# Performance work log

Measured on AMD Instinct MI355X. Metric: run time of the kernel, lower is better.

The kernel has to match this reference:

```python
"""Two-layer interleaved hybrid decoder trunk (post-norm, DeepNorm residual scaling).

Layer i uses token mixer (i mod 2): layer 0 = multi-head latent attention (MLA, DeepSeek-V3 style,
low-rank compressed q / kv latents plus a decoupled rotary key shared across heads), layer 1 =
MoBA block-sparse attention (256-position key blocks, per-query top-3 fully-past blocks chosen by
q . mean(k_block), plus the query's own block with a causal mask, keys/values gathered). Every
mixer is followed by a dense SwiGLU FFN. Each sub-layer: x <- LayerNorm(alpha * x + f(x)).

Inputs:  x (BATCH, SEQ, D_MODEL) float32 plus per-layer stacked weights.
Output:  (BATCH, SEQ, D_MODEL).
"""
import jax, jax.numpy as jnp
from jax import lax

D_MODEL = 1024
BATCH = 1
SEQ = 16384
DEPTH = 2

N_MIXERS = 2
ROPE_THETA = 500000.0
Q_BLOCK = 128
NEG_INF = -1e30
LN_EPS = 1e-5
RMS_EPS = 1e-6
MLA_HEADS = 8
MLA_Q_RANK = 384
MLA_KV_RANK = 256
MLA_NOPE_DIM = 128
MLA_ROPE_DIM = 64
MLA_V_DIM = 128
MLA_QK_DIM = MLA_NOPE_DIM + MLA_ROPE_DIM
MOBA_HEADS = 8
MOBA_HEAD_DIM = D_MODEL // MOBA_HEADS
MOBA_ROT_DIM = MOBA_HEAD_DIM // 4
MOBA_BLOCK = 256
MOBA_TOPK = 3
MOBA_Q_CHUNK = 32
D_FF = -(-(8 * D_MODEL) // (3 * 256)) * 256
DEEPNORM_ALPHA = (2 * DEPTH) ** 0.25
DEEPNORM_BETA = (8 * DEPTH) ** -0.25
N_MLA_LAYERS = (DEPTH + 1) // 2
N_MOBA_LAYERS = DEPTH // 2


def layer_norm(x, g, b):
    xf = x.astype(jnp.float32)
    mu = xf.mean(-1, keepdims=True)
    var = jnp.square(xf - mu).mean(-1, keepdims=True)
    return ((xf - mu) * lax.rsqrt(var + LN_EPS) * g + b).astype(x.dtype)


def rms_norm(x, g):
    xf = x.astype(jnp.float32)
    return (xf * lax.rsqrt(jnp.square(xf).mean(-1, keepdims=True) + RMS_EPS) * g).astype(x.dtype)


def rotary_tables(seq_len, rot_dim):
    inv_freq = ROPE_THETA ** (-jnp.arange(0, rot_dim, 2, dtype=jnp.float32) / rot_dim)
    ang = jnp.arange(seq_len, dtype=jnp.float32)[:, None] * inv_freq[None, :]
    return jnp.cos(ang), jnp.sin(ang)


def apply_rope(x, cos, sin):
    x1, x2 = jnp.split(x, 2, axis=-1)
    out = jnp.concatenate([x1 * cos - x2 * sin, x2 * cos + x1 * sin], axis=-1)
    return out.astype(x.dtype)


def partial_rope(x, cos, sin):
    return jnp.concatenate([apply_rope(x[..., :MOBA_ROT_DIM], cos, sin), x[..., MOBA_ROT_DIM:]], axis=-1)


def mla_mixer(x, cos, sin, w_dqkv, q_norm, w_uq, kv_norm, w_ukv, w_o):
    B, S, _ = x.shape
    H = MLA_HEADS
    lat = x @ w_dqkv
    c_q, c_kv, k_rope = jnp.split(lat, [MLA_Q_RANK, MLA_Q_RANK + MLA_KV_RANK], axis=-1)
    q = (rms_norm(c_q, q_norm) @ w_uq).reshape(B, S, H, MLA_QK_DIM).transpose(0, 2, 1, 3)
    q_nope = q[..., :MLA_NOPE_DIM]
    q_rope = apply_rope(q[..., MLA_NOPE_DIM:], cos, sin)
    k_rope = apply_rope(k_rope, cos, sin)
    kv = (rms_norm(c_kv, kv_norm) @ w_ukv).reshape(B, S, H, MLA_NOPE_DIM + MLA_V_DIM).transpose(0, 2, 1, 3)
    k_nope, v = kv[..., :MLA_NOPE_DIM], kv[..., MLA_NOPE_DIM:]
    scale = MLA_QK_DIM ** -0.5
    kpos = jnp.arange(S)

    def attend_block(i):
        start = i * Q_BLOCK
        qn = lax.dynamic_slice_in_dim(q_nope, start, Q_BLOCK, axis=2)
        qr = lax.dynamic_slice_in_dim(q_rope, start, Q_BLOCK, axis=2)
        s = (jnp.einsum('bhqd,bhkd->bhqk', qn, k_nope)
             + jnp.einsum('bhqr,bkr->bhqk', qr, k_rope)).astype(jnp.float32) * scale
        qpos = start + jnp.arange(Q_BLOCK)
        s = jnp.where(kpos[None, :] <= qpos[:, None], s, NEG_INF)
        p = jax.nn.softmax(s, axis=-1).astype(v.dtype)
        return jnp.einsum('bhqk,bhkv->bhqv', p, v)

    out = lax.map(attend_block, jnp.arange(S // Q_BLOCK))
    out = out.transpose(1, 0, 3, 2, 4).reshape(B, S, H * MLA_V_DIM)
    return out @ w_o


def moba_mixer(x, cos, sin, w_qkv, w_o):
    B, S, _ = x.shape
    H, Dh = MOBA_HEADS, MOBA_HEAD_DIM
    qkv = (x @ w_qkv).reshape(B, S, 3, H, Dh).transpose(2, 0, 3, 1, 4)
    q = partial_rope(qkv[0], cos, sin)
    k = partial_rope(qkv[1], cos, sin)
    v = qkv[2]
    nb = max(-(-S // MOBA_BLOCK), MOBA_TOPK)
    pad = nb * MOBA_BLOCK - S
    k_blocks = jnp.pad(k, ((0, 0), (0, 0), (0, pad), (0, 0))).reshape(B, H, nb, MOBA_BLOCK, Dh)
    v_blocks = jnp.pad(v, ((0, 0), (0, 0), (0, pad), (0, 0))).reshape(B, H, nb, MOBA_BLOCK, Dh)
    k_mean = k_blocks.astype(jnp.float32).mean(axis=3).astype(k.dtype)
    scale = Dh ** -0.5
    bi = jnp.arange(B)[:, None, None, None]
    hi = jnp.arange(H)[None, :, None, None]
    blk_ids = jnp.arange(nb)
    offs = jnp.arange(MOBA_BLOCK)
    n_sel = MOBA_TOPK * MOBA_BLOCK

    def attend_chunk(i):
        start = i * MOBA_Q_CHUNK
        qc = lax.dynamic_slice_in_dim(q, start, MOBA_Q_CHUNK, axis=2)
        qpos = start + jnp.arange(MOBA_Q_CHUNK)
        own = start // MOBA_BLOCK
        gate = jnp.einsum('bhqd,bhnd->bhqn', qc, k_mean).astype(jnp.float32)
        gate = jnp.where(blk_ids < own, gate, NEG_INF)
        _, sel = lax.top_k(gate, MOBA_TOPK)
        sel_valid = sel < own
        k_sel = k_blocks[bi, hi, sel]
        v_sel = v_blocks[bi, hi, sel]
        s_sel = jnp.einsum('bhqd,bhqnkd->bhqnk', qc, k_sel).astype(jnp.float32) * scale
        s_sel = jnp.where(sel_valid[..., None], s_sel, NEG_INF).reshape(B, H, MOBA_Q_CHUNK, n_sel)
        k_own = lax.dynamic_index_in_dim(k_blocks, own, axis=2, keepdims=False)
        v_own = lax.dynamic_index_in_dim(v_blocks, own, axis=2, keepdims=False)
        s_own = jnp.einsum('bhqd,bhkd->bhqk', qc, k_own).astype(jnp.float32) * scale
        kpos = own * MOBA_BLOCK + offs
        s_own = jnp.where(kpos[None, :] <= qpos[:, None], s_own, NEG_INF)
        p = jax.nn.softmax(jnp.concatenate([s_sel, s_own], axis=-1), axis=-1).astype(v.dtype)
        p_sel = p[..., :n_sel].reshape(B, H, MOBA_Q_CHUNK, MOBA_TOPK, MOBA_BLOCK)
        p_own = p[..., n_sel:]
        return (jnp.einsum('bhqnk,bhqnkd->bhqd', p_sel, v_sel)
                + jnp.einsum('bhqk,bhkd->bhqd', p_own, v_own))

    out = lax.map(attend_chunk, jnp.arange(S // MOBA_Q_CHUNK))
    out = out.transpose(1, 0, 3, 2, 4).reshape(B, S, H * Dh)
    return out @ w_o


def swiglu(x, w_in, w_out):
    g, u = jnp.split(x @ w_in, 2, axis=-1)
    return (jax.nn.silu(g) * u) @ w_out


def setup_inputs(seed: int = 0) -> dict:
    key = jax.random.key(seed)
    ks = jax.random.split(key, 20)
    nrm = lambda k, shape, fan_in, gain=1.0: jax.random.normal(k, shape, jnp.float32) * (fan_in ** -0.5) * gain
    gain_vec = lambda k, shape: 1.0 + 0.02 * jax.random.normal(k, shape, jnp.float32)
    Lm, Lb, L = N_MLA_LAYERS, N_MOBA_LAYERS, DEPTH
    return {
        "x": jax.random.normal(ks[0], (BATCH, SEQ, D_MODEL), jnp.float32),
        "mla_w_dqkv": nrm(ks[1], (Lm, D_MODEL, MLA_Q_RANK + MLA_KV_RANK + MLA_ROPE_DIM), D_MODEL),
        "mla_q_norm": gain_vec(ks[2], (Lm, MLA_Q_RANK)),
        "mla_w_uq": nrm(ks[3], (Lm, MLA_Q_RANK, MLA_HEADS * MLA_QK_DIM), MLA_Q_RANK),
        "mla_kv_norm": gain_vec(ks[4], (Lm, MLA_KV_RANK)),
        "mla_w_ukv": nrm(ks[5], (Lm, MLA_KV_RANK, MLA_HEADS * (MLA_NOPE_DIM + MLA_V_DIM)), MLA_KV_RANK),
        "mla_w_o": nrm(ks[6], (Lm, MLA_HEADS * MLA_V_DIM, D_MODEL), MLA_HEADS * MLA_V_DIM, DEEPNORM_BETA),
        "moba_w_qkv": nrm(ks[7], (Lb, D_MODEL, 3 * MOBA_HEADS * MOBA_HEAD_DIM), D_MODEL),
        "moba_w_o": nrm(ks[8], (Lb, MOBA_HEADS * MOBA_HEAD_DIM, D_MODEL), MOBA_HEADS * MOBA_HEAD_DIM, DEEPNORM_BETA),
        "ffn_w_in": nrm(ks[9], (L, D_MODEL, 2 * D_FF), D_MODEL),
        "ffn_w_out": nrm(ks[10], (L, D_FF, D_MODEL), D_FF, DEEPNORM_BETA),
        "ln_mix_g": gain_vec(ks[11], (L, D_MODEL)),
        "ln_mix_b": 0.02 * jax.random.normal(ks[12], (L, D_MODEL), jnp.float32),
        "ln_ffn_g": gain_vec(ks[13], (L, D_MODEL)),
        "ln_ffn_b": 0.02 * jax.random.normal(ks[14], (L, D_MODEL), jnp.float32),
    }


def reference(x, mla_w_dqkv, mla_q_norm, mla_w_uq, mla_kv_norm, mla_w_ukv, mla_w_o,
              moba_w_qkv, moba_w_o, ffn_w_in, ffn_w_out, ln_mix_g, ln_mix_b, ln_ffn_g, ln_ffn_b):
    S = x.shape[1]
    cos_mla, sin_mla = rotary_tables(S, MLA_ROPE_DIM)
    cos_moba, sin_moba = rotary_tables(S, MOBA_ROT_DIM)
    for i in range(DEPTH):
        j = i // N_MIXERS
        if i % N_MIXERS == 0:
            h = mla_mixer(x, cos_mla, sin_mla, mla_w_dqkv[j], mla_q_norm[j], mla_w_uq[j],
                          mla_kv_norm[j], mla_w_ukv[j], mla_w_o[j])
        else:
            h = moba_mixer(x, cos_moba, sin_moba, moba_w_qkv[j], moba_w_o[j])
        x = layer_norm(DEEPNORM_ALPHA * x + h, ln_mix_g[i], ln_mix_b[i])
        x = layer_norm(DEEPNORM_ALPHA * x + swiglu(x, ffn_w_in[i], ffn_w_out[i]), ln_ffn_g[i], ln_ffn_b[i])
    return x
```

## Files before the change

kernel.hip:

```cpp
#include <hip/hip_runtime.h>
#include <hip/hip_cooperative_groups.h>
#include <cstdint>
#include <cstdio>
namespace cg = cooperative_groups;

#ifndef MK_MULTI
#define MK_MULTI 0
#endif
#define PROBE_MASK 0u

#define DI __device__ __forceinline__
typedef unsigned short bf16_t;
typedef short bf16x8 __attribute__((ext_vector_type(8)));
typedef short s16x4 __attribute__((ext_vector_type(4)));
typedef float f32x4 __attribute__((ext_vector_type(4)));
typedef float f32x16 __attribute__((ext_vector_type(16)));
typedef unsigned u32x4 __attribute__((ext_vector_type(4)));
typedef unsigned u32x2 __attribute__((ext_vector_type(2)));

constexpr int S = 16384, DM = 1024, DFF = 2816;
constexpr int NTHR = 512;
constexpr size_t MiB = 1u << 20;
constexpr size_t WS_CTL = 0;
constexpr size_t WS_COSM = 1 * MiB, WS_SINM = 3 * MiB;
// ... 56 lines not shown
                tile[kk * 65 + nn] = v;
            }
        }
        __syncthreads();
        {
            const int kk = (tid & 31) * 2;
#pragma unroll
            for (int i = 0; i < 4; ++i) {
                const int nn = (tid >> 5) + 16 * i;
                *(unsigned*)(Wt + (size_t)(n0 + nn) * K + k0 + kk) = cvtpk(tile[kk * 65 + nn], tile[(kk + 1) * 65 + nn]);
            }
        }
    }
}

DI void prep_phase(const Params& P) {
    unsigned char* ws = P.ws;
    const int tid = threadIdx.x;
    const size_t gt = (size_t)blockIdx.x * NTHR + tid, gs = (size_t)gridDim.x * NTHR;
    {
        const float* x = P.in[0]; bf16_t* xb = (bf16_t*)(ws + WS_XB);
        for (size_t i = gt; i < (size_t)S * DM / 8; i += gs) {
            const f32x4 a = *(const f32x4*)(x + i * 8), b = *(const f32x4*)(x + i * 8 + 4);
            u32x4 w = {cvtpk(a[0], a[1]), cvtpk(a[2], a[3]), cvtpk(b[0], b[1]), cvtpk(b[2], b[3])};
            *(u32x4*)(xb + i * 8) = w;
        }
    }
    {
        float* cm = (float*)(ws + WS_COSM); float* sm = (float*)(ws + WS_SINM); float* cb = (float*)(ws + WS_COSB); float* sb = (float*)(ws + WS_SINB);
        for (size_t i = gt; i < (size_t)S * 32; i += gs) {
            const int pos = (int)(i >> 5), f = (int)(i & 31);
            const double rev = (double)pos * kInvFreq[f] * 0.15915494309189535;
            const float fr = (float)(rev - floor(rev));
            const float c = __builtin_amdgcn_cosf(fr), s = __builtin_amdgcn_sinf(fr);
            cm[i] = c; sm[i] = s;
            if ((f & 1) == 0) { cb[pos * 16 + (f >> 1)] = c; sb[pos * 16 + (f >> 1)] = s; }
        }
    }
    wtrans(P.in[1], 1024, 704, (bf16_t*)(ws + WS_W0_DQKV), 768, 1, nullptr);
    wtrans(P.in[3], 384, 1536, (bf16_t*)(ws + WS_W0_UQ), 1536, 2, P.in[2]);
    wtrans(P.in[5], 256, 2048, (bf16_t*)(ws + WS_W0_UKV), 2048, 0, P.in[4]);
    wtrans(P.in[6], 1024, 1024, (bf16_t*)(ws + WS_W0_O), 1024, 0, nullptr);
    wtrans(P.in[7], 1024, 3072, (bf16_t*)(ws + WS_W1_QKV), 3072, 3, nullptr);
    wtrans(P.in[8], 1024, 1024, (bf16_t*)(ws + WS_W1_O), 1024, 0, nullptr);
    wtrans(P.in[9], 1024, 2 * DFF, (bf16_t*)(ws + WS_W0_IN), 2 * DFF, 4, nullptr);
    wtrans(P.in[9] + (size_t)1024 * 2 * DFF, 1024, 2 * DFF, (bf16_t*)(ws + WS_W1_IN), 2 * DFF, 4, nullptr);
    wtrans(P.in[10], DFF, 1024, (bf16_t*)(ws + WS_W0_OUT), 1024, 0, nullptr);
    wtrans(P.in[10] + (size_t)DFF * 1024, DFF, 1024, (bf16_t*)(ws + WS_W1_OUT), 1024, 0, nullptr);
}

DI void ln_phase(const float* __restrict__ Y, const float* __restrict__ g, const float* __restrict__ b, float* __restrict__ XF, bf16_t* __restrict__ XBo) {
    const int tid = threadIdx.x, wave = tid >> 6, lane = tid & 63;
    for (int row = blockIdx.x * 8 + wave; row < S; row += gridDim.x * 8) {
        const f32x4* yr = (const f32x4*)(Y + (size_t)row * DM);
        f32x4 v[4];
#pragma unroll
        for (int i = 0; i < 4; ++i) v[i] = yr[lane + 64 * i];
        float s = 0.f;
#pragma unroll
        for (int i = 0; i < 4; ++i) s += (v[i][0] + v[i][1]) + (v[i][2] + v[i][3]);
        s = wave_sum(s);
        const float mean = s * (1.0f / DM);
        float q = 0.f;
#pragma unroll
        for (int i = 0; i < 4; ++i) { const f32x4 d = v[i] - mean; q += (d[0] * d[0] + d[1] * d[1]) + (d[2] * d[2] + d[3] * d[3]); }
        q = wave_sum(q);
        const float rstd = rsqrtf(q * (1.0f / DM) + 1e-5f);
#pragma unroll
        for (int i = 0; i < 4; ++i) {
            const int col = (lane + 64 * i) * 4;
            const f32x4 gg = *(const f32x4*)(g + col), bb = *(const f32x4*)(b + col);
            const f32x4 o = (v[i] - mean) * rstd * gg + bb;
            *(f32x4*)(XF + (size_t)row * DM + col) = o;
            if (XBo) { u32x2 w = {cvtpk(o[0], o[1]), cvtpk(o[2], o[3])}; *(u32x2*)(XBo + (size_t)row * DM + col) = w; }
        }
    }
}

constexpr int BM = 256, BK = 64, HALF = 128, HT = HALF * BK, NXCD = 8, WGM = 8;
DI int lds_byte(int r, int c) { int st = (r >> 4) * 2 + (c >> 5), rr = r & 15, cc = c & 31, ob = rr * 64 + cc * 2; return st * 1024 + (ob ^ (((ob >> 9) & 1) << 5)); }
DI void stage_rc(int b, int& R, int& C) { int st = b / 1024, sb = b % 1024, swz = sb ^ (((sb >> 9) & 1) << 5); R = (st >> 1) * 16 + swz / 64; C = (st & 1) * 32 + (swz % 64) / 2; }

#define LAS __attribute__((address_space(3)))
template <class Epi>
DI void gemm_tile(const bf16_t* __restrict__ A, int lda, const bf16_t* __restrict__ Bt, int K, int pm, int pn, const Epi& epi) {
    LAS unsigned char* lds = (LAS unsigned char*)g_lds;
    constexpr int HTB = HT * 2;
#define SA(b, h) (((b) * 2 + (h)) * HTB)
#define SB(b, h) ((4 + (b) * 2 + (h)) * HTB)
#define STAGE(bufoff, gbase, voff) do { _Pragma("unroll") for (int _i = 0; _i < 2; ++_i) \
        __builtin_amdgcn_global_load_lds((const unsigned*)((const char*)(gbase) + (voff)[_i]), (LAS unsigned*)(lds + (bufoff) + ldsw + _i * 8192), 16, 0, 0); } while (0)
#define LDA(dst, b, h) do { _Pragma("unroll") for (int m = 0; m < 4; ++m) _Pragma("unroll") for (int k = 0; k < 2; ++k) dst[m][k] = *(const LAS bf16x8*)(lds + SA(b, h) + aoff + m * 2048 + k * 1024); } while (0)
#define LDB(dst, b, h) do { _Pragma("unroll") for (int n = 0; n < 2; ++n) _Pragma("unroll") for (int k = 0; k < 2; ++k) dst[n][k] = *(const LAS bf16x8*)(lds + SB(b, h) + boff + n * 2048 + k * 1024); } while (0)
#define MMA(ai, bj, At_, Bt_) do { __builtin_amdgcn_s_setprio(1); \
    _Pragma("unroll") for (int m = 0; m < 4; ++m) _Pragma("unroll") for (int n = 0; n < 2; ++n) _Pragma("unroll") for (int k = 0; k < 2; ++k) \
      acc[ai][bj][m][n] = __builtin_amdgcn_mfma_f32_16x16x32_bf16(Bt_[n][k], At_[m][k], acc[ai][bj][m][n], 0, 0, 0); \
    __builtin_amdgcn_s_setprio(0); } while (0)
#define WAIT_V(n) asm volatile("s_waitcnt vmcnt(" #n ")" ::: "memory")
#define WAIT_L(n) asm volatile("s_waitcnt lgkmcnt(" #n ")" ::: "memory")
#define BAR __builtin_amdgcn_s_barrier()
#define SCHED __builtin_amdgcn_sched_barrier(0)
    __syncthreads();
    epi.pre(pm);
    int tid = threadIdx.x; asm volatile("" : "+v"(tid));
    const int wid = __builtin_amdgcn_readfirstlane(tid >> 6), lane = tid & 63, wr = wid >> 2, wc = wid & 3, fr = lane & 15, fq = lane >> 4;
    unsigned voffA[2], voffB[2];
#pragma unroll
    for (int i = 0; i < 2; ++i) { int R, C; stage_rc(tid * 16 + i * 8192, R, C); voffA[i] = (unsigned)(R * lda + C) * 2u; voffB[i] = (unsigned)(R * K + C) * 2u; }
    const size_t kstep = (size_t)(BK * 2), hA = (size_t)HALF * lda * 2, hB = (size_t)HALF * K * 2;
    const unsigned ldsw = (unsigned)wid * 1024u;
    const int aoff = lds_byte(wr * 64 + fr, fq * 8), boff = lds_byte(wc * 32 + fr, fq * 8);
    const char* cA = (const char*)A + (size_t)pm * 2 * hA; const char* cB = (const char*)Bt + (size_t)pn * 2 * hB;
    f32x4 acc[2][2][4][2];
#pragma unroll
    for (int a = 0; a < 2; ++a)
#pragma unroll
        for (int b = 0; b < 2; ++b)
#pragma unroll
            for (int m = 0; m < 4; ++m)
#pragma unroll
                for (int n = 0; n < 2; ++n) acc[a][b][m][n] = (f32x4){0.f, 0.f, 0.f, 0.f};
    bf16x8 At[4][2], B0[2][2], B1[2][2];
    const int nt = K / BK;
    STAGE(SB(0, 0), cB, voffB); STAGE(SA(0, 0), cA, voffA); STAGE(SB(0, 1), cB + hB, voffB); STAGE(SA(0, 1), cA + hA, voffA);
    if (wr == 1) BAR;
    WAIT_V(4); BAR;
    STAGE(SB(1, 0), cB + kstep, voffB); STAGE(SA(1, 0), cA + kstep, voffA); STAGE(SB(1, 1), cB + hB + kstep, voffB);
    WAIT_V(6); BAR;
    for (int t = 0; t < nt - 2; t += 2) {
        const char* a1 = cA + (size_t)(t + 1) * kstep;
        const char* a2 = cA + (size_t)(t + 2) * kstep; const char* b2 = cB + (size_t)(t + 2) * kstep;
        const char* a3 = a2 + kstep; const char* b3 = b2 + kstep;
        LDB(B0, 0, 0); SCHED; LDA(At, 0, 0); STAGE(SA(1, 1), a1 + hA, voffA);
        WAIT_L(8); BAR; WAIT_L(0); MMA(0, 0, At, B0); BAR; SCHED;
        LDB(B1, 0, 1); STAGE(SB(0, 0), b2, voffB);
        BAR; WAIT_L(0); MMA(0, 1, At, B1); BAR;
        LDA(At, 0, 1); STAGE(SA(0, 0), a2, voffA);
        BAR; WAIT_L(0); MMA(1, 0, At, B0); BAR; SCHED;
        STAGE(SB(0, 1), b2 + hB, voffB);
        WAIT_V(6); BAR; MMA(1, 1, At, B1); BAR;
        LDB(B0, 1, 0); SCHED; LDA(At, 1, 0); STAGE(SA(0, 1), a2 + hA, voffA);
        WAIT_L(8); BAR; WAIT_L(0); MMA(0, 0, At, B0); BAR; SCHED;
        LDB(B1, 1, 1); STAGE(SB(1, 0), b3, voffB);
        BAR; WAIT_L(0); MMA(0, 1, At, B1); BAR;
        LDA(At, 1, 1); STAGE(SA(1, 0), a3, voffA);
        BAR; WAIT_L(0); MMA(1, 0, At, B0); BAR; SCHED;
        STAGE(SB(1, 1), b3 + hB, voffB);
        WAIT_V(6); BAR; MMA(1, 1, At, B1); BAR;
    }
    { LDB(B0, 0, 0); LDA(At, 0, 0); STAGE(SA(1, 1), cA + (size_t)(nt - 1) * kstep + hA, voffA);
      BAR; WAIT_L(0); MMA(0, 0, At, B0); BAR;
      LDB(B1, 0, 1); BAR; WAIT_L(0); MMA(0, 1, At, B1); BAR;
      LDA(At, 0, 1); WAIT_V(4); BAR; WAIT_L(0); MMA(1, 0, At, B0); MMA(1, 1, At, B1); BAR; }
    { LDB(B0, 1, 0); LDA(At, 1, 0); WAIT_V(2); BAR; WAIT_L(0); MMA(0, 0, At, B0); BAR;
      LDB(B1, 1, 1); WAIT_V(0); BAR; WAIT_L(0); MMA(0, 1, At, B1); BAR;
      LDA(At, 1, 1); BAR; WAIT_L(0); MMA(1, 0, At, B0); MMA(1, 1, At, B1); BAR; }
    if (wr == 0) BAR;
    epi(acc, pm, pn, wr, wc, fr, fq);
#undef SA
#undef SB
#undef STAGE
#undef LDA
#undef LDB
#undef MMA
}

template <class Epi>
DI void gemm_phase(const bf16_t* A, int lda, const bf16_t* Bt, int K, int nM, int nN, const Epi& epi, int cshift = 0) {
    const int nwg = nM * nN, G = gridDim.x;
    const int c = ((int)blockIdx.x + cshift) % G;
    for (int i = 0;; ++i) {
        const long L = (long)i * G + c; if (L >= nwg) break;
        int wgid = (int)L;
        { const int q = nwg / NXCD, r = nwg % NXCD, xcd = wgid % NXCD, off = wgid / NXCD; wgid = (xcd < r ? xcd * (q + 1) : r * (q + 1) + (xcd - r) * q) + off; }
        const int nig = WGM * nN, gid = wgid / nig, fm = gid * WGM, gsz = (nM - fm) < WGM ? (nM - fm) : WGM;
        const int pm = fm + ((wgid % nig) % gsz), pn = (wgid % nig) / gsz;
        gemm_tile<Epi>(A, lda, Bt, K, pm, pn, epi);
    }
}

#define EPI_LOOP_BEGIN \
    _Pragma("unroll") for (int ai = 0; ai < 2; ++ai) _Pragma("unroll") for (int m = 0; m < 4; ++m) { \
        const int rl = ai * HALF + wr * 64 + m * 16 + fr; const int row = pm * BM + rl; (void)rl; \
        _Pragma("unroll") for (int bj = 0; bj < 2; ++bj) _Pragma("unroll") for (int n = 0; n < 2; ++n) { \
            const int col = pn * BM + bj * HALF + wc * 32 + n * 16 + fq * 4; f32x4 v = acc[ai][bj][m][n];
#define EPI_LOOP_END } }

DI void st_bf4(bf16_t* p, f32x4 v) { u32x2 w = {cvtpk(v[0], v[1]), cvtpk(v[2], v[3])}; *(u32x2*)p = w; }
DI f32x4 rope4(f32x4 v, const float* ct, const float* st) {
    const float c0 = ct[0], s0 = st[0], c1 = ct[1], s1 = st[1];
    return (f32x4){v[0] * c0 - v[1] * s0, v[1] * c0 + v[0] * s0, v[2] * c1 - v[3] * s1, v[3] * c1 + v[2] * s1};
}

struct EpiLat {
    bf16_t* LAT; bf16_t* KR; const float* cosM; const float* sinM;
    DI void pre(int) const {}
    DI void operator()(const f32x4 (&acc)[2][2][4][2], int pm, int pn, int wr, int wc, int fr, int fq) const {
        EPI_LOOP_BEGIN
            if (col < 640) st_bf4(LAT + (size_t)row * 640 + col, v);
            else if (col < 704) { const int i0 = (col - 640) >> 1; st_bf4(KR + (size_t)row * 64 + (col - 640), rope4(v, cosM + row * 32 + i0, sinM + row * 32 + i0)); }
        EPI_LOOP_END
    }
};
constexpr float QSCALE_A = 0.10411754627697264f;
constexpr float QSCALE_B = 0.12751743082459868f;
template <int KK> DI void rs_pre(const bf16_t* A, int lda, int pm) {
    float* rs = (float*)(g_lds + 131072);
    int tid = threadIdx.x; asm volatile("" : "+v"(tid));
    const int row = tid >> 1, half = tid & 1;
    const bf16_t* p = A + (size_t)(pm * BM + row) * lda + half * (KK / 2);
    float ss = 0.f;
#pragma unroll 4
    for (int i = 0; i < KK / 16; ++i) {
        const bf16x8 v = *(const bf16x8*)(p + i * 8);
#pragma unroll
        for (int j = 0; j < 8; ++j) { const float f = bf2f((unsigned short)v[j]); ss += f * f; }
    }
    ss += __shfl_xor(ss, 1);
    if (!half) rs[row] = rsqrtf(ss * (1.0f / KK) + 1e-6f);
}
struct EpiQ {
    const bf16_t* A; bf16_t* Q; const float* cosM; const float* sinM;
    DI void pre(int pm) const { rs_pre<384>(A, 640, pm); }
    DI void operator()(const f32x4 (&acc)[2][2][4][2], int pm, int pn, int wr, int wc, int fr, int fq) const {
        const float* rs = (const float*)(g_lds + 131072);
        EPI_LOOP_BEGIN
            v = v * (rs[rl] * QSCALE_A);
            const int c = col % 192;
            if (c >= 128) { const int i0 = (c - 128) >> 1; v = rope4(v, cosM + row * 32 + i0, sinM + row * 32 + i0); }
            st_bf4(Q + (size_t)row * 1536 + col, v);
        EPI_LOOP_END
    }
};
struct EpiKV {
    const bf16_t* A; bf16_t* KV;
    DI void pre(int pm) const { rs_pre<256>(A, 640, pm); }
    DI void operator()(const f32x4 (&acc)[2][2][4][2], int pm, int pn, int wr, int wc, int fr, int fq) const {
        const float* rs = (const float*)(g_lds + 131072);
        EPI_LOOP_BEGIN
            v = v * rs[rl];
            st_bf4(KV + (size_t)row * 2048 + col, v);
        EPI_LOOP_END
    }
};
struct EpiRes {
    const float* R; float* Y;
    DI void pre(int) const {}
    DI void operator()(const f32x4 (&acc)[2][2][4][2], int pm, int pn, int wr, int wc, int fr, int fq) const {
        EPI_LOOP_BEGIN
            const f32x4 r = *(const f32x4*)(R + (size_t)row * DM + col);
            *(f32x4*)(Y + (size_t)row * DM + col) = r * 1.4142135623730951f + v;
        EPI_LOOP_END
    }
};
struct EpiSwiglu {
    bf16_t* H;
    DI void pre(int) const {}
    DI void operator()(const f32x4 (&acc)[2][2][4][2], int pm, int pn, int wr, int wc, int fr, int fq) const {
#pragma unroll
        for (int ai = 0; ai < 2; ++ai)
#pragma unroll
            for (int m = 0; m < 4; ++m) {
                const int row = pm * BM + ai * HALF + wr * 64 + m * 16 + fr;
#pragma unroll
                for (int bj = 0; bj < 2; ++bj) {
                    const f32x4 g = acc[ai][bj][m][0], u = acc[ai][bj][m][1];
                    f32x4 h;
#pragma unroll
                    for (int j = 0; j < 4; ++j) h[j] = g[j] * __builtin_amdgcn_rcpf(1.0f + __builtin_amdgcn_exp2f(-1.4426950408889634f * g[j])) * u[j];
                    st_bf4(H + (size_t)row * DFF + pn * 128 + bj * 64 + wc * 16 + fq * 4, h);
                }
            }
    }
};
struct EpiMobaQKV {
    bf16_t* QKV; const float* cosB; const float* sinB;
    DI void pre(int) const {}
    DI void operator()(const f32x4 (&acc)[2][2][4][2], int pm, int pn, int wr, int wc, int fr, int fq) const {
        EPI_LOOP_BEGIN
            if (col < 2048) { const int c = col & 127; if (c < 32) { const int i0 = c >> 1; v = rope4(v, cosB + row * 16 + i0, sinB + row * 16 + i0); } }
            if (col < 1024) v = v * QSCALE_B;
            st_bf4(QKV + (size_t)row * 3072 + col, v);
        EPI_LOOP_END
    }
};

constexpr int AL_K0 = 0, AL_KB = 24576, AL_V0 = 49152, AL_VB = 16384, AL_W = 81920;
#define MFMA32(a, b, c) __builtin_amdgcn_mfma_f32_32x32x16_bf16((a), (b), (c), 0, 0, 0)
DI void dma16(const void* g, unsigned ldsoff) {
    __builtin_amdgcn_global_load_lds((const unsigned*)g, (LAS unsigned*)((LAS unsigned char*)g_lds + ldsoff), 16, 0, 0);
}
DI bf16x8 pack8(const f32x16& x, int s) {
    u32x4 w = {cvtpk(x[8 * s], x[8 * s + 1]), cvtpk(x[8 * s + 2], x[8 * s + 3]), cvtpk(x[8 * s + 4], x[8 * s + 5]), cvtpk(x[8 * s + 6], x[8 * s + 7])};
    return __builtin_bit_cast(bf16x8, w);
}
template <int ND> struct KBase { int b[ND == 12 ? 4 : 8]; };
template <int ND> DI KBase<ND> make_kbase(int r32, int hi) {
    KBase<ND> k;
    if constexpr (ND == 12) {
#pragma unroll
        for (int dd = 0; dd < 4; ++dd) k.b[dd] = r32 * 384 + (((dd * 2 + hi) ^ ((r32 >> 1) & 7)) << 4);
    } else {
#pragma unroll
        for (int dd = 0; dd < 8; ++dd) k.b[dd] = r32 * 256 + (((dd * 2 + hi) ^ (r32 & 15)) << 4);
    }
    return k;
}
DI unsigned v_lane_base(int lane) {
    const int i16 = lane & 15, g = lane >> 4, rowq = i16 >> 2, pp = i16 & 3, colblk = g & 1, hi = g >> 1;
    return (unsigned)(hi * 1024 + rowq * 64 + colblk * 32 + pp * 8);
}
template <int ND>
DI void attn_tile(int kbuf_off, unsigned vb, const KBase<ND>& kb, const bf16x8* qr, f32x16 (&o)[4], float& m, float& l, bool domask, int qrel, float* alw, int r32, int hi) {
    f32x16 p0 = {}, p1 = {};
    constexpr int RS = (ND == 12) ? 384 : 256;
    const unsigned char* kbuf = g_lds + kbuf_off;
#pragma unroll
    for (int dg = 0; dg < ND / 2; ++dg) {
        bf16x8 b0[2], b1[2];
#pragma unroll
        for (int i = 0; i < 2; ++i) {
            const int d0 = dg * 2 + i;
            const unsigned char* a = (ND == 12) ? (kbuf + kb.b[d0 & 3] + (d0 >> 2) * 128) : (kbuf + kb.b[d0 & 7]);
            b0[i] = *(const bf16x8*)a; b1[i] = *(const bf16x8*)(a + 32 * RS);
        }
#pragma unroll
        for (int i = 0; i < 2; ++i) { p0 = MFMA32(b0[i], qr[dg * 2 + i], p0); p1 = MFMA32(b1[i], qr[dg * 2 + i], p1); }
        __builtin_amdgcn_sched_barrier(0);
    }
    if (domask) {
        const float NEG = -__builtin_inff();
#pragma unroll
        for (int r = 0; r < 16; ++r) { const int k0 = (r & 3) + 8 * (r >> 2) + 4 * hi; if (k0 > qrel) p0[r] = NEG; if (k0 + 32 > qrel) p1[r] = NEG; }
    }
    float mx = p0[0];
#pragma unroll
    for (int r = 1; r < 16; ++r) mx = fmaxf(mx, p0[r]);
#pragma unroll
    for (int r = 0; r < 16; ++r) mx = fmaxf(mx, p1[r]);
    mx = fmaxf(mx, __shfl_xor(mx, 32));
    if (!__all(mx - m <= 11.0f)) {
        const float mn = fmaxf(m, mx);
        const float alpha = __builtin_amdgcn_exp2f(m - mn);
        m = mn; l *= alpha;
        if (hi == 0) alw[r32] = alpha;
        asm volatile("s_waitcnt lgkmcnt(0)" ::: "memory");
#pragma unroll
        for (int r = 0; r < 16; ++r) { const float a = alw[crow(r, hi)];
#pragma unroll
            for (int d0 = 0; d0 < 4; ++d0) o[d0][r] *= a; }
        asm volatile("s_waitcnt lgkmcnt(0)" ::: "memory");
    }
    float ps = 0.f;
#pragma unroll
    for (int r = 0; r < 16; ++r) { p0[r] = __builtin_amdgcn_exp2f(p0[r] - m); ps += p0[r]; }
#pragma unroll
    for (int r = 0; r < 16; ++r) { p1[r] = __builtin_amdgcn_exp2f(p1[r] - m); ps += p1[r]; }
    l += ps;
    const bf16x8 pa0 = pack8(p0, 0), pa1 = pack8(p0, 1), pa2 = pack8(p1, 0), pa3 = pack8(p1, 1);
// ... 281 lines not shown
        }
        __syncthreads();
    }
}

#define XB_TMO      128
#define XB_XCNT(j)  (256  + 64 * (j))
#define XB_XSUB(j)  (1280 + 64 * (j))
#define XB_XGEN(j)  (2304 + 64 * (j))
#define XB_TOP      3328
#define XB_TOPGEN   3392
#define XB_SPIN_CAP (1u << 18)
DI unsigned xb_ld(unsigned* p)              { return __hip_atomic_load(p, __ATOMIC_RELAXED, __HIP_MEMORY_SCOPE_AGENT); }
DI unsigned xb_add(unsigned* p, unsigned v) { return __hip_atomic_fetch_add(p, v, __ATOMIC_RELAXED, __HIP_MEMORY_SCOPE_AGENT); }
DI unsigned xb_xcc_id() { return (unsigned)__builtin_amdgcn_s_getreg((3 << 11) | 20) & 0xFu; }
#define XB_SPIN(cond, bar) do { unsigned _sp = 0; while (cond) { __builtin_amdgcn_s_sleep(1); \
    if ((++_sp & 255u) == 0u) { if (xb_ld(&(bar)[XB_TMO])) break; if (_sp > XB_SPIN_CAP) { atomicAdd(&(bar)[XB_TMO], 1u); break; } } } } while (0)
struct XcdBarrier { unsigned* bar; unsigned x; volatile LAS unsigned* st; };
DI XcdBarrier xcd_barrier_post(unsigned* bar, volatile LAS unsigned* st) {
    XcdBarrier b; b.bar = bar; b.x = xb_xcc_id(); b.st = st;
    if (threadIdx.x == 0) (void)xb_add(&bar[XB_XCNT(b.x)], 1u);
    return b;
}
DI void xcd_barrier_complete(unsigned* bar, unsigned x, unsigned& nloc, unsigned& nx) {
    const unsigned G = gridDim.x * gridDim.y * gridDim.z;
    unsigned sum, cnt, mine, sp = 0u;
    for (;;) {
        sum = 0u; cnt = 0u; mine = 0u;
#pragma unroll
        for (unsigned j = 0; j < 16; ++j) { const unsigned c = xb_ld(&bar[XB_XCNT(j)]); sum += c; cnt += (c > 0u) ? 1u : 0u; mine = (j == x) ? c : mine; }
        if (sum == G) break;
        __builtin_amdgcn_s_sleep(1);
        if ((++sp & 255u) == 0u) { if (xb_ld(&bar[XB_TMO])) break; if (sp > XB_SPIN_CAP) { atomicAdd(&bar[XB_TMO], 1u); break; } }
    }
    nloc = mine > 0u ? mine : 1u; nx = cnt > 0u ? cnt : 1u;
}
DI void xcd_barrier(const XcdBarrier& b) {
    asm volatile("s_waitcnt vmcnt(0)" ::: "memory");
    __syncthreads();
    if (threadIdx.x == 0) {
        unsigned* bar = b.bar;
        __builtin_amdgcn_s_waitcnt(0);
        unsigned nloc = b.st[0], nx = b.st[1];
        if (nloc == 0u) { xcd_barrier_complete(bar, b.x, nloc, nx); b.st[0] = nloc; b.st[1] = nx; }
        const unsigned old = xb_add(&bar[XB_XSUB(b.x)], 1u);
        const unsigned gen = old / nloc;
        if (old + 1u == (gen + 1u) * nloc) {
            __builtin_amdgcn_fence(__ATOMIC_RELEASE, "agent");
            asm volatile("s_waitcnt vmcnt(0)" ::: "memory");
            const unsigned og = xb_add(&bar[XB_TOP], 1u);
            const unsigned tg = og / nx;
            if (og + 1u == (tg + 1u) * nx) xb_add(&bar[XB_TOPGEN], 1u);
            else XB_SPIN(xb_ld(&bar[XB_TOPGEN]) == tg, bar);
            __builtin_amdgcn_fence(__ATOMIC_ACQUIRE, "agent");
            xb_add(&bar[XB_XGEN(b.x)], 1u);
            asm volatile("s_waitcnt vmcnt(0)" ::: "memory");
        } else {
            XB_SPIN(xb_ld(&bar[XB_XGEN(b.x)]) == gen, bar);
            __builtin_amdgcn_fence(__ATOMIC_ACQUIRE, "agent");
            asm volatile("s_waitcnt vmcnt(0)" ::: "memory");
        }
    }
    __syncthreads();
}

constexpr int NPHASE = 19;
__global__ void __launch_bounds__(NTHR) fwd_megakernel(Params P) {
    unsigned char* ws = P.ws;
    const float* cosM = (const float*)(ws + WS_COSM); const float* sinM = (const float*)(ws + WS_SINM);
    const float* cosB = (const float*)(ws + WS_COSB); const float* sinB = (const float*)(ws + WS_SINB);
    bf16_t* XB = (bf16_t*)(ws + WS_XB);
    float* XF = P.out;
    const int lo = P.ph_lo, hi = P.ph_hi;
#define IN(k) (lo <= (k) && (k) < hi)
    volatile LAS unsigned* xst = (volatile LAS unsigned*)((LAS unsigned char*)g_lds + 131072 + 4096);
    if (threadIdx.x < 2) xst[threadIdx.x] = 0u;
    __syncthreads();
    XcdBarrier xbar; xbar.bar = (unsigned*)(ws + WS_CTL) + 4096; xbar.x = 0; xbar.st = xst;
    if (hi - lo > 1) xbar = xcd_barrier_post((unsigned*)(ws + WS_CTL) + 4096, xst);
    if (lo < 0) cg::this_grid().sync();
#define SEAM(k) do { if (IN(k) && IN((k) + 1)) xcd_barrier(xbar); } while (0)
    if (IN(0)) prep_phase(P);
    SEAM(0);
    if (IN(1)) { EpiLat e{(bf16_t*)(ws + WS_LAT), (bf16_t*)(ws + WS_KR), cosM, sinM};
        gemm_phase(XB, 1024, (const bf16_t*)(ws + WS_W0_DQKV), 1024, 64, 3, e); }
    SEAM(1);
    if (IN(2)) {
        { EpiQ e{(const bf16_t*)(ws + WS_LAT), (bf16_t*)(ws + WS_Q), cosM, sinM};
          gemm_phase((const bf16_t*)(ws + WS_LAT), 640, (const bf16_t*)(ws + WS_W0_UQ), 384, 64, 6, e); }
        { EpiKV e{(const bf16_t*)(ws + WS_LAT) + 384, (bf16_t*)(ws + WS_KV)};
          gemm_phase((const bf16_t*)(ws + WS_LAT) + 384, 640, (const bf16_t*)(ws + WS_W0_UKV), 256, 64, 8, e, 128); }
    }
    SEAM(2);
    if (IN(3)) mla_attn_phase(P);
    SEAM(3);
    if (IN(4)) { EpiRes e{P.in[0], (float*)(ws + WS_Y)};
        gemm_phase((const bf16_t*)(ws + WS_AO), 1024, (const bf16_t*)(ws + WS_W0_O), 1024, 64, 4, e); }
    SEAM(4);
    if (IN(5)) ln_phase((const float*)(ws + WS_Y), P.in[11], P.in[12], XF, XB);
    SEAM(5);
    if (IN(6)) { EpiSwiglu e{(bf16_t*)(ws + WS_H)};
        gemm_phase(XB, 1024, (const bf16_t*)(ws + WS_W0_IN), 1024, 64, 22, e); }
    SEAM(6);
    if (IN(7)) { EpiRes e{XF, (float*)(ws + WS_Y)};
        gemm_phase((const bf16_t*)(ws + WS_H), DFF, (const bf16_t*)(ws + WS_W0_OUT), DFF, 64, 4, e); }
    SEAM(7);
    if (IN(8)) ln_phase((const float*)(ws + WS_Y), P.in[13], P.in[14], XF, XB);
    SEAM(8);
    if (IN(9)) { EpiMobaQKV e{(bf16_t*)(ws + WS_QKV), cosB, sinB};
        gemm_phase(XB, 1024, (const bf16_t*)(ws + WS_W1_QKV), 1024, 64, 12, e); }
    SEAM(9);
    if (IN(10)) moba_kmean_phase(P);
    SEAM(10);
    if (IN(11)) moba_gate_phase(P);
    SEAM(11);
    if (IN(12)) moba_sel_phase(P);
    SEAM(12);
    if (IN(13)) moba_own_phase(P);
    SEAM(13);
    if (IN(14)) { EpiRes e{XF, (float*)(ws + WS_Y1)};
        gemm_phase((const bf16_t*)(ws + WS_QKV), 3072, (const bf16_t*)(ws + WS_W1_O), 1024, 64, 4, e); }
    SEAM(14);
    if (IN(15)) ln_phase((const float*)(ws + WS_Y1), P.in[11] + DM, P.in[12] + DM, XF, XB);
    SEAM(15);
    if (IN(16)) { EpiSwiglu e{(bf16_t*)(ws + WS_H)};
        gemm_phase(XB, 1024, (const bf16_t*)(ws + WS_W1_IN), 1024, 64, 22, e); }
    SEAM(16);
    if (IN(17)) { EpiRes e{XF, (float*)(ws + WS_Y)};
        gemm_phase((const bf16_t*)(ws + WS_H), DFF, (const bf16_t*)(ws + WS_W1_OUT), DFF, 64, 4, e); }
    SEAM(17);
    if (IN(18)) ln_phase((const float*)(ws + WS_Y), P.in[13] + DM, P.in[14] + DM, XF, nullptr);
#undef IN
#undef SEAM
}

extern "C" void kernel_launch(void* const* d_in, const int* in_sizes, int n_in, void* d_out, int out_size, void* d_ws, size_t ws_size, hipStream_t stream) {
    static int grid = 0;
    if (grid == 0) {
        if (n_in != 15 || out_size != S * DM || ws_size < WS_END) { fprintf(stderr, "kernel_launch: unexpected shapes (n_in %d out %d ws %zu)\n", n_in, out_size, ws_size); grid = -1; return; }
        int dev = 0, cus = 0, per_cu = 0;
        (void)hipGetDevice(&dev);
        (void)hipDeviceGetAttribute(&cus, hipDeviceAttributeMultiprocessorCount, dev);
        (void)hipFuncSetAttribute((const void*)fwd_megakernel, hipFuncAttributeMaxDynamicSharedMemorySize, LDS_BYTES);
        (void)hipOccupancyMaxActiveBlocksPerMultiprocessor(&per_cu, (const void*)fwd_megakernel, NTHR, LDS_BYTES);
        if (per_cu < 1) per_cu = 1;
        grid = cus * per_cu;
        if (grid <= 0) grid = 256;
    }
    if (grid < 0) return;
    (void)hipMemsetAsync((char*)d_ws + WS_CTL, 0, 1 * MiB, stream);
    Params p{};
    for (int i = 0; i < 15; ++i) p.in[i] = (const float*)d_in[i];
    p.out = (float*)d_out; p.ws = (unsigned char*)d_ws;
#if MK_MULTI
    for (int ph = 0; ph < NPHASE; ++ph) {
        p.ph_lo = ph; p.ph_hi = ph + 1;
        for (int rep = 0; rep < (((PROBE_MASK >> ph) & 1u) ? 2 : 1); ++rep)
            hipLaunchKernelGGL(fwd_megakernel, dim3(grid), dim3(NTHR), LDS_BYTES, stream, p);
    }
#else
    p.ph_lo = 0; p.ph_hi = NPHASE;
    void* args[] = {&p};
    hipError_t e = hipLaunchCooperativeKernel((const void*)fwd_megakernel, dim3(grid), dim3(NTHR), args, LDS_BYTES, stream);
    if (e != hipSuccess) fprintf(stderr, "cooperative launch failed: %s (grid %d)\n", hipGetErrorString(e), grid);
#endif
}
```

Before: 2.093 ms.

## Make GEMM phase persistent with cross-tile prefetch and epilogue-computed RMS partials

Merges the per-tile GEMM into a persistent loop that prefetches the next tile's first K-slices during the current tile's final iterations, removing the prologue/epilogue pipeline drain between tiles. It also computes per-row sum-of-squares partials in the latent GEMM epilogue and stores them in the output buffer as scratch. The q/kv RMS-norm pre-pass then reads those partials instead of re-reading the bf16 latent rows. This adds complexity, reuses P.out as scratch, and uses fp32 accumulators rather than rounded bf16 values for the norm, so results may shift slightly.

```diff
diff --git a/kernel.hip b/kernel.hip
--- a/kernel.hip
+++ b/kernel.hip
@@ -162,8 +162,17 @@
 DI void stage_rc(int b, int& R, int& C) { int st = b / 1024, sb = b % 1024, swz = sb ^ (((sb >> 9) & 1) << 5); R = (st >> 1) * 16 + swz / 64; C = (st & 1) * 32 + (swz % 64) / 2; }
 
 #define LAS __attribute__((address_space(3)))
+struct Unit { int pm, pn; };
+DI bool unit_next(int i, int G, int c, int nM, int nN, Unit& u) {
+    const int nwg = nM * nN;
+    const long L = (long)i * G + c; if (L >= nwg) return false;
+    int wgid = (int)L;
+    { const int q = nwg / NXCD, r = nwg % NXCD, xcd = wgid % NXCD, off = wgid / NXCD; wgid = (xcd < r ? xcd * (q + 1) : r * (q + 1) + (xcd - r) * q) + off; }
+    const int nig = WGM * nN, gid = wgid / nig, fm = gid * WGM, gsz = (nM - fm) < WGM ? (nM - fm) : WGM;
+    u.pm = fm + ((wgid % nig) % gsz); u.pn = (wgid % nig) / gsz; return true;
+}
 template <class Epi>
-DI void gemm_tile(const bf16_t* __restrict__ A, int lda, const bf16_t* __restrict__ Bt, int K, int pm, int pn, const Epi& epi) {
+DI void gemm_phase(const bf16_t* __restrict__ A, int lda, const bf16_t* __restrict__ Bt, int K, int nM, int nN, const Epi& E, int cshift = 0) {
     LAS unsigned char* lds = (LAS unsigned char*)g_lds;
     constexpr int HTB = HT * 2;
 #define SA(b, h) (((b) * 2 + (h)) * HTB)
@@ -180,83 +189,75 @@
 #define WAIT_L(n) asm volatile("s_waitcnt lgkmcnt(" #n ")" ::: "memory")
 #define BAR __builtin_amdgcn_s_barrier()
 #define SCHED __builtin_amdgcn_sched_barrier(0)
+#define ACC_ZERO() do { _Pragma("unroll") for (int a_ = 0; a_ < 2; ++a_) _Pragma("unroll") for (int b_ = 0; b_ < 2; ++b_) _Pragma("unroll") for (int m_ = 0; m_ < 4; ++m_) \
+    _Pragma("unroll") for (int n_ = 0; n_ < 2; ++n_) acc[a_][b_][m_][n_] = (f32x4){0.f, 0.f, 0.f, 0.f}; } while (0)
     __syncthreads();
-    epi.pre(pm);
     int tid = threadIdx.x; asm volatile("" : "+v"(tid));
     const int wid = __builtin_amdgcn_readfirstlane(tid >> 6), lane = tid & 63, wr = wid >> 2, wc = wid & 3, fr = lane & 15, fq = lane >> 4;
+    const int G = gridDim.x, c = ((int)blockIdx.x + cshift) % G;
     unsigned voffA[2], voffB[2];
 #pragma unroll
     for (int i = 0; i < 2; ++i) { int R, C; stage_rc(tid * 16 + i * 8192, R, C); voffA[i] = (unsigned)(R * lda + C) * 2u; voffB[i] = (unsigned)(R * K + C) * 2u; }
     const size_t kstep = (size_t)(BK * 2), hA = (size_t)HALF * lda * 2, hB = (size_t)HALF * K * 2;
     const unsigned ldsw = (unsigned)wid * 1024u;
     const int aoff = lds_byte(wr * 64 + fr, fq * 8), boff = lds_byte(wc * 32 + fr, fq * 8);
-    const char* cA = (const char*)A + (size_t)pm * 2 * hA; const char* cB = (const char*)Bt + (size_t)pn * 2 * hB;
+    const int nt = K / BK;
+    Unit cur, nxt; int ui = 0;
+    if (!unit_next(0, G, c, nM, nN, cur)) return;
     f32x4 acc[2][2][4][2];
-#pragma unroll
-    for (int a = 0; a < 2; ++a)
-#pragma unroll
-        for (int b = 0; b < 2; ++b)
-#pragma unroll
-            for (int m = 0; m < 4; ++m)
-#pragma unroll
-                for (int n = 0; n < 2; ++n) acc[a][b][m][n] = (f32x4){0.f, 0.f, 0.f, 0.f};
+    ACC_ZERO();
     bf16x8 At[4][2], B0[2][2], B1[2][2];
-    const int nt = K / BK;
+    const char* cA = (const char*)A + (size_t)cur.pm * 2 * hA; const char* cB = (const char*)Bt + (size_t)cur.pn * 2 * hB;
     STAGE(SB(0, 0), cB, voffB); STAGE(SA(0, 0), cA, voffA); STAGE(SB(0, 1), cB + hB, voffB); STAGE(SA(0, 1), cA + hA, voffA);
     if (wr == 1) BAR;
     WAIT_V(4); BAR;
     STAGE(SB(1, 0), cB + kstep, voffB); STAGE(SA(1, 0), cA + kstep, voffA); STAGE(SB(1, 1), cB + hB + kstep, voffB);
     WAIT_V(6); BAR;
-    for (int t = 0; t < nt - 2; t += 2) {
-        const char* a1 = cA + (size_t)(t + 1) * kstep;
-        const char* a2 = cA + (size_t)(t + 2) * kstep; const char* b2 = cB + (size_t)(t + 2) * kstep;
-        const char* a3 = a2 + kstep; const char* b3 = b2 + kstep;
-        LDB(B0, 0, 0); SCHED; LDA(At, 0, 0); STAGE(SA(1, 1), a1 + hA, voffA);
-        WAIT_L(8); BAR; WAIT_L(0); MMA(0, 0, At, B0); BAR; SCHED;
-        LDB(B1, 0, 1); STAGE(SB(0, 0), b2, voffB);
-        BAR; WAIT_L(0); MMA(0, 1, At, B1); BAR;
-        LDA(At, 0, 1); STAGE(SA(0, 0), a2, voffA);
-        BAR; WAIT_L(0); MMA(1, 0, At, B0); BAR; SCHED;
-        STAGE(SB(0, 1), b2 + hB, voffB);
-        WAIT_V(6); BAR; MMA(1, 1, At, B1); BAR;
-        LDB(B0, 1, 0); SCHED; LDA(At, 1, 0); STAGE(SA(0, 1), a2 + hA, voffA);
-        WAIT_L(8); BAR; WAIT_L(0); MMA(0, 0, At, B0); BAR; SCHED;
-        LDB(B1, 1, 1); STAGE(SB(1, 0), b3, voffB);
-        BAR; WAIT_L(0); MMA(0, 1, At, B1); BAR;
-        LDA(At, 1, 1); STAGE(SA(1, 0), a3, voffA);
-        BAR; WAIT_L(0); MMA(1, 0, At, B0); BAR; SCHED;
-        STAGE(SB(1, 1), b3 + hB, voffB);
-        WAIT_V(6); BAR; MMA(1, 1, At, B1); BAR;
-    }
-    { LDB(B0, 0, 0); LDA(At, 0, 0); STAGE(SA(1, 1), cA + (size_t)(nt - 1) * kstep + hA, voffA);
-      BAR; WAIT_L(0); MMA(0, 0, At, B0); BAR;
-      LDB(B1, 0, 1); BAR; WAIT_L(0); MMA(0, 1, At, B1); BAR;
-      LDA(At, 0, 1); WAIT_V(4); BAR; WAIT_L(0); MMA(1, 0, At, B0); MMA(1, 1, At, B1); BAR; }
-    { LDB(B0, 1, 0); LDA(At, 1, 0); WAIT_V(2); BAR; WAIT_L(0); MMA(0, 0, At, B0); BAR;
-      LDB(B1, 1, 1); WAIT_V(0); BAR; WAIT_L(0); MMA(0, 1, At, B1); BAR;
-      LDA(At, 1, 1); BAR; WAIT_L(0); MMA(1, 0, At, B0); MMA(1, 1, At, B1); BAR; }
-    if (wr == 0) BAR;
-    epi(acc, pm, pn, wr, wc, fr, fq);
+    for (;;) {
+        const bool has_next = unit_next(ui + 1, G, c, nM, nN, nxt);
+        const char* nA = has_next ? (const char*)A + (size_t)nxt.pm * 2 * hA : cA; const char* nB = has_next ? (const char*)Bt + (size_t)nxt.pn * 2 * hB : cB;
+#pragma unroll 1
+        for (int t = 0; t < nt; t += 2) {
+            const bool last = (t == nt - 2);
+            const char* a1 = cA + (size_t)(t + 1) * kstep;
+            const char* a2 = last ? nA : cA + (size_t)(t + 2) * kstep; const char* b2 = last ? nB : cB + (size_t)(t + 2) * kstep;
+            const char* a3 = a2 + kstep; const char* b3 = b2 + kstep;
+            LDB(B0, 0, 0); SCHED; LDA(At, 0, 0); STAGE(SA(1, 1), a1 + hA, voffA);
+            WAIT_L(8); BAR; WAIT_L(0); MMA(0, 0, At, B0); BAR; SCHED;
+            LDB(B1, 0, 1); STAGE(SB(0, 0), b2, voffB);
+            BAR; WAIT_L(0); MMA(0, 1, At, B1); BAR;
+            LDA(At, 0, 1); STAGE(SA(0, 0), a2, voffA);
+            BAR; WAIT_L(0); MMA(1, 0, At, B0); BAR; SCHED;
+            STAGE(SB(0, 1), b2 + hB, voffB);
+            WAIT_V(6); BAR; MMA(1, 1, At, B1); BAR;
+            LDB(B0, 1, 0); SCHED; LDA(At, 1, 0); STAGE(SA(0, 1), a2 + hA, voffA);
+            WAIT_L(8); BAR; WAIT_L(0); MMA(0, 0, At, B0); BAR; SCHED;
+            LDB(B1, 1, 1); STAGE(SB(1, 0), b3, voffB);
+            BAR; WAIT_L(0); MMA(0, 1, At, B1); BAR;
+            LDA(At, 1, 1); STAGE(SA(1, 0), a3, voffA);
+            BAR; WAIT_L(0); MMA(1, 0, At, B0); BAR; SCHED;
+            STAGE(SB(1, 1), b3 + hB, voffB);
+            WAIT_V(6); BAR; MMA(1, 1, At, B1); BAR;
+        }
+        if (wr == 0) BAR;
+        if (Epi::HAS_PRE) { E.pre(cur.pm); __syncthreads(); }
+        { int t2 = threadIdx.x; asm volatile("" : "+v"(t2));
+          const int w2 = t2 >> 6, l2 = t2 & 63;
+          E(acc, cur.pm, cur.pn, w2 >> 2, w2 & 3, l2 & 15, l2 >> 4); }
+        if (!has_next) break;
+        ACC_ZERO();
+        cur = nxt; cA = nA; cB = nB; ++ui;
+        if (wr == 1) BAR;
+    }
+    WAIT_V(0);
+    BAR;
 #undef SA
 #undef SB
 #undef STAGE
 #undef LDA
 #undef LDB
 #undef MMA
-}
-
-template <class Epi>
-DI void gemm_phase(const bf16_t* A, int lda, const bf16_t* Bt, int K, int nM, int nN, const Epi& epi, int cshift = 0) {
-    const int nwg = nM * nN, G = gridDim.x;
-    const int c = ((int)blockIdx.x + cshift) % G;
-    for (int i = 0;; ++i) {
-        const long L = (long)i * G + c; if (L >= nwg) break;
-        int wgid = (int)L;
-        { const int q = nwg / NXCD, r = nwg % NXCD, xcd = wgid % NXCD, off = wgid / NXCD; wgid = (xcd < r ? xcd * (q + 1) : r * (q + 1) + (xcd - r) * q) + off; }
-        const int nig = WGM * nN, gid = wgid / nig, fm = gid * WGM, gsz = (nM - fm) < WGM ? (nM - fm) : WGM;
-        const int pm = fm + ((wgid % nig) % gsz), pn = (wgid % nig) / gsz;
-        gemm_tile<Epi>(A, lda, Bt, K, pm, pn, epi);
-    }
+#undef ACC_ZERO
 }
 
 #define EPI_LOOP_BEGIN \
@@ -273,58 +274,76 @@
 }
 
 struct EpiLat {
-    bf16_t* LAT; bf16_t* KR; const float* cosM; const float* sinM;
+    bf16_t* LAT; bf16_t* KR; const float* cosM; const float* sinM; float* SSQP;
+    static constexpr bool HAS_PRE = false;
     DI void pre(int) const {}
     DI void operator()(const f32x4 (&acc)[2][2][4][2], int pm, int pn, int wr, int wc, int fr, int fq) const {
         EPI_LOOP_BEGIN
             if (col < 640) st_bf4(LAT + (size_t)row * 640 + col, v);
             else if (col < 704) { const int i0 = (col - 640) >> 1; st_bf4(KR + (size_t)row * 64 + (col - 640), rope4(v, cosM + row * 32 + i0, sinM + row * 32 + i0)); }
         EPI_LOOP_END
+#pragma unroll
+        for (int ai = 0; ai < 2; ++ai)
+#pragma unroll
+            for (int m = 0; m < 4; ++m) {
+                const int row = pm * BM + ai * HALF + wr * 64 + m * 16 + fr;
+#pragma unroll
+                for (int bj = 0; bj < 2; ++bj) {
+                    const f32x4 a = acc[ai][bj][m][0], b = acc[ai][bj][m][1];
+                    float s = (a[0] * a[0] + a[1] * a[1]) + (a[2] * a[2] + a[3] * a[3]) + (b[0] * b[0] + b[1] * b[1]) + (b[2] * b[2] + b[3] * b[3]);
+                    s += __shfl_xor(s, 16); s += __shfl_xor(s, 32);
+                    const int g = pn * 8 + bj * 4 + wc;
+                    if (fq == 0 && g < 20) SSQP[(size_t)row * 24 + g] = s;
+                }
+            }
     }
 };
 constexpr float QSCALE_A = 0.10411754627697264f;
 constexpr float QSCALE_B = 0.12751743082459868f;
-template <int KK> DI void rs_pre(const bf16_t* A, int lda, int pm) {
+template <int G0, int NG> DI void rs_pre(const float* SSQP, int pm) {
     float* rs = (float*)(g_lds + 131072);
     int tid = threadIdx.x; asm volatile("" : "+v"(tid));
-    const int row = tid >> 1, half = tid & 1;
-    const bf16_t* p = A + (size_t)(pm * BM + row) * lda + half * (KK / 2);
-    float ss = 0.f;
-#pragma unroll 4
-    for (int i = 0; i < KK / 16; ++i) {
-        const bf16x8 v = *(const bf16x8*)(p + i * 8);
-#pragma unroll
-        for (int j = 0; j < 8; ++j) { const float f = bf2f((unsigned short)v[j]); ss += f * f; }
-    }
-    ss += __shfl_xor(ss, 1);
-    if (!half) rs[row] = rsqrtf(ss * (1.0f / KK) + 1e-6f);
+    if (tid < 256) {
+        const float* p = SSQP + (size_t)(pm * BM + tid) * 24 + G0;
+        float ss = 0.f;
+#pragma unroll
+        for (int i = 0; i < NG / 4; ++i) { const f32x4 v = *(const f32x4*)(p + 4 * i); ss += (v[0] + v[1]) + (v[2] + v[3]); }
+        rs[tid] = rsqrtf(ss * (1.0f / (NG * 32)) + 1e-6f);
+    }
 }
 struct EpiQ {
-    const bf16_t* A; bf16_t* Q; const float* cosM; const float* sinM;
-    DI void pre(int pm) const { rs_pre<384>(A, 640, pm); }
+    const float* SSQP; bf16_t* Q; const float* cosM; const float* sinM;
+    static constexpr bool HAS_PRE = true;
+    DI void pre(int pm) const { rs_pre<0, 12>(SSQP, pm); }
     DI void operator()(const f32x4 (&acc)[2][2][4][2], int pm, int pn, int wr, int wc, int fr, int fq) const {
-        const float* rs = (const float*)(g_lds + 131072);
+        int fro = wr * 64 + fr; asm volatile("" : "+v"(fro));
+        const float* rs = (const float*)(g_lds + 131072) + fro;
         EPI_LOOP_BEGIN
-            v = v * (rs[rl] * QSCALE_A);
+            v = v * (rs[ai * HALF + m * 16] * QSCALE_A);
             const int c = col % 192;
             if (c >= 128) { const int i0 = (c - 128) >> 1; v = rope4(v, cosM + row * 32 + i0, sinM + row * 32 + i0); }
             st_bf4(Q + (size_t)row * 1536 + col, v);
+            if (bj == 1 && n == 1) __builtin_amdgcn_sched_barrier(0);
         EPI_LOOP_END
     }
 };
 struct EpiKV {
-    const bf16_t* A; bf16_t* KV;
-    DI void pre(int pm) const { rs_pre<256>(A, 640, pm); }
+    const float* SSQP; bf16_t* KV;
+    static constexpr bool HAS_PRE = true;
+    DI void pre(int pm) const { rs_pre<12, 8>(SSQP, pm); }
     DI void operator()(const f32x4 (&acc)[2][2][4][2], int pm, int pn, int wr, int wc, int fr, int fq) const {
-        const float* rs = (const float*)(g_lds + 131072);
+        int fro = wr * 64 + fr; asm volatile("" : "+v"(fro));
+        const float* rs = (const float*)(g_lds + 131072) + fro;
         EPI_LOOP_BEGIN
-            v = v * rs[rl];
+            v = v * rs[ai * HALF + m * 16];
             st_bf4(KV + (size_t)row * 2048 + col, v);
+            if (bj == 1 && n == 1) __builtin_amdgcn_sched_barrier(0);
         EPI_LOOP_END
     }
 };
 struct EpiRes {
     const float* R; float* Y;
+    static constexpr bool HAS_PRE = false;
     DI void pre(int) const {}
     DI void operator()(const f32x4 (&acc)[2][2][4][2], int pm, int pn, int wr, int wc, int fr, int fq) const {
         EPI_LOOP_BEGIN
@@ -335,6 +354,7 @@
 };
 struct EpiSwiglu {
     bf16_t* H;
+    static constexpr bool HAS_PRE = false;
     DI void pre(int) const {}
     DI void operator()(const f32x4 (&acc)[2][2][4][2], int pm, int pn, int wr, int wc, int fr, int fq) const {
 #pragma unroll
@@ -355,6 +375,7 @@
 };
 struct EpiMobaQKV {
     bf16_t* QKV; const float* cosB; const float* sinB;
+    static constexpr bool HAS_PRE = false;
     DI void pre(int) const {}
     DI void operator()(const f32x4 (&acc)[2][2][4][2], int pm, int pn, int wr, int wc, int fr, int fq) const {
         EPI_LOOP_BEGIN
@@ -802,13 +823,13 @@
 #define SEAM(k) do { if (IN(k) && IN((k) + 1)) xcd_barrier(xbar); } while (0)
     if (IN(0)) prep_phase(P);
     SEAM(0);
-    if (IN(1)) { EpiLat e{(bf16_t*)(ws + WS_LAT), (bf16_t*)(ws + WS_KR), cosM, sinM};
+    if (IN(1)) { EpiLat e{(bf16_t*)(ws + WS_LAT), (bf16_t*)(ws + WS_KR), cosM, sinM, P.out  };
         gemm_phase(XB, 1024, (const bf16_t*)(ws + WS_W0_DQKV), 1024, 64, 3, e); }
     SEAM(1);
     if (IN(2)) {
-        { EpiQ e{(const bf16_t*)(ws + WS_LAT), (bf16_t*)(ws + WS_Q), cosM, sinM};
+        { EpiQ e{P.out, (bf16_t*)(ws + WS_Q), cosM, sinM};
           gemm_phase((const bf16_t*)(ws + WS_LAT), 640, (const bf16_t*)(ws + WS_W0_UQ), 384, 64, 6, e); }
-        { EpiKV e{(const bf16_t*)(ws + WS_LAT) + 384, (bf16_t*)(ws + WS_KV)};
+        { EpiKV e{P.out, (bf16_t*)(ws + WS_KV)};
           gemm_phase((const bf16_t*)(ws + WS_LAT) + 384, 640, (const bf16_t*)(ws + WS_W0_UKV), 256, 64, 8, e, 128); }
     }
     SEAM(2);
```

After: 2.038 ms. 1.03x faster.
